# Optimization experiments

Hardware: AMD Instinct MI355X
Metric: run time of the kernel (lower is better)

Reference implementation:

```python
import math
import jax, jax.numpy as jnp
from jax import lax

D_MODEL = 1024
BATCH = 8
SEQ = 4096
DEPTH = 2

CHUNK = 64
SSD_HEADS = 16
SSD_HEAD_DIM = 64
SSD_INNER = SSD_HEADS * SSD_HEAD_DIM
SSD_GROUPS = 2
SSD_STATE = 128
SSD_CONV = 4
SSD_CHUNK = CHUNK
SSD_CONV_DIM = SSD_INNER + 2 * SSD_GROUPS * SSD_STATE
SGU_BLOCK = 128
SGU_GROUPS = 8
SGU_WIDTH = 1024
SGU_GROUP_DIM = SGU_WIDTH // SGU_GROUPS
EVEN_IN = SSD_INNER + SSD_CONV_DIM + SSD_HEADS + 2 * SGU_WIDTH
EVEN_MIX = SSD_INNER + SGU_WIDTH
DIFF_HEADS = 8
DIFF_HEAD_DIM = 64
DIFF_V_DIM = 2 * DIFF_HEAD_DIM
DIFF_QK = DIFF_HEADS * 2 * DIFF_HEAD_DIM
Q_BLOCK = 128
D_FF = 4 * D_MODEL
DEEPNORM_ALPHA = (2 * DEPTH) ** 0.25
DEEPNORM_BETA = (8 * DEPTH) ** -0.25
N_EVEN = (DEPTH + 1) // 2
N_ODD = DEPTH // 2
LN_EPS = 1e-5


def layer_norm(x, g, b):
    xf = x.astype(jnp.float32)
    mu = jnp.mean(xf, axis=-1, keepdims=True)
    var = jnp.mean(jnp.square(xf - mu), axis=-1, keepdims=True)
    y = (xf - mu) * lax.rsqrt(var + LN_EPS) * g.astype(jnp.float32) + b.astype(jnp.float32)
    return y.astype(x.dtype)


def rms_norm(x, w):
    xf = x.astype(jnp.float32)
    y = xf * lax.rsqrt(jnp.mean(jnp.square(xf), axis=-1, keepdims=True) + LN_EPS)
    return (y * w.astype(jnp.float32)).astype(x.dtype)


def causal_dwconv(x, w, b):
    c = x.shape[-1]
    y = lax.conv_general_dilated(x, w[:, None, :].astype(x.dtype), window_strides=(1,),
                                 padding=[(SSD_CONV - 1, 0)],
                                 dimension_numbers=('NWC', 'WIO', 'NWC'),
                                 feature_group_count=c)
    return y + b.astype(x.dtype)


def ssd_chunked_scan(x, dt, a, bm, cm):
    bsz, s, h, p = x.shape
    L = SSD_CHUNK
    nc = s // L
    g = SSD_GROUPS
    hg = h // g
    n = bm.shape[-1]
    xdt = (x * dt[..., None]).reshape(bsz, nc, L, g, hg, p)
    da = (dt * a).reshape(bsz, nc, L, g, hg)
    bm = bm.reshape(bsz, nc, L, g, n)
    cm = cm.reshape(bsz, nc, L, g, n)
    a_cs = jnp.cumsum(da, axis=2)
    causal = jnp.tril(jnp.ones((L, L), dtype=bool))
    seg = a_cs[:, :, :, None] - a_cs[:, :, None, :]
    decay = jnp.exp(jnp.where(causal[None, None, :, :, None, None], seg, -jnp.inf))
    cb = jnp.einsum('bctgn,bcsgn->bctsg', cm, bm)
    y_diag = jnp.einsum('bctsgh,bcsghp->bctghp', cb[..., None] * decay, xdt)
    state_decay = jnp.exp(a_cs[:, :, -1:] - a_cs)
    chunk_states = jnp.einsum('bclgn,bclgh,bclghp->bcghpn', bm, state_decay, xdt)
    chunk_decay = jnp.exp(a_cs[:, :, -1])

    def step(state, inp):
        s_c, d_c = inp
        return d_c[..., None, None] * state + s_c, state

    h0 = jnp.zeros((bsz, g, hg, p, n), jnp.float32)
    _, prev = lax.scan(step, h0, (jnp.moveaxis(chunk_states, 1, 0), jnp.moveaxis(chunk_decay, 1, 0)))
    prev = jnp.moveaxis(prev, 0, 1)
    y_off = jnp.einsum('bctgn,bcghpn,bctgh->bctghp', cm, prev, jnp.exp(a_cs))
    return (y_diag + y_off).reshape(bsz, s, h, p)


def ssd_mixer(z, xbc, dt_raw, conv_w, conv_b, dt_bias, a_log, d_skip, norm_w):
    bsz, s, _ = z.shape
    f32 = jnp.float32
    xbc = jax.nn.silu(causal_dwconv(xbc, conv_w, conv_b))
    xs, bm, cm = jnp.split(xbc, [SSD_INNER, SSD_INNER + SSD_GROUPS * SSD_STATE], axis=-1)
    xs = xs.astype(f32).reshape(bsz, s, SSD_HEADS, SSD_HEAD_DIM)
    bm = bm.astype(f32).reshape(bsz, s, SSD_GROUPS, SSD_STATE)
    cm = cm.astype(f32).reshape(bsz, s, SSD_GROUPS, SSD_STATE)
    dt = jax.nn.softplus(dt_raw.astype(f32) + dt_bias.astype(f32))
    a = -jnp.exp(a_log.astype(f32))
    y = ssd_chunked_scan(xs, dt, a, bm, cm) + xs * d_skip.astype(f32)[:, None]
    y = y.reshape(bsz, s, SSD_INNER) * jax.nn.silu(z.astype(f32))
    yg = y.reshape(bsz, s, SSD_GROUPS, SSD_INNER // SSD_GROUPS)
    yg = yg * lax.rsqrt(jnp.mean(jnp.square(yg), axis=-1, keepdims=True) + LN_EPS)
    y = yg.reshape(bsz, s, SSD_INNER) * norm_w.astype(f32)
    return y.astype(z.dtype)


def sgu_mixer(proj, ln_g, ln_b, w_s, b_s):
    bsz, s, _ = proj.shape
    u, v = jnp.split(jax.nn.gelu(proj, approximate=False), 2, axis=-1)
    v = layer_norm(v, ln_g, ln_b)
    nb = s // SGU_BLOCK
    v = v.reshape(bsz, nb, SGU_BLOCK, SGU_GROUPS, SGU_GROUP_DIM)
    cpos = jnp.arange(SGU_BLOCK) // CHUNK
    mask = cpos[:, None] >= cpos[None, :]
    w = jnp.where(mask[None], w_s, jnp.zeros_like(w_s))
    mixed = jnp.einsum('gts,bnsgc->bntgc', w, v) + b_s.T[None, None, :, :, None]
    return u * mixed.reshape(bsz, s, SGU_WIDTH)


def alibi_slopes(n_heads):
    return jnp.exp2(-8.0 * jnp.arange(1, n_heads + 1, dtype=jnp.float32) / n_heads)


def diff_attention(x, w_qkv, lq1, lk1, lq2, lk2, subln_w, w_out, lambda_init):
    bsz, s, _ = x.shape
    f32 = jnp.float32
    qkv = x @ w_qkv
    q, k, v = jnp.split(qkv, [DIFF_QK, 2 * DIFF_QK], axis=-1)
    q = q.reshape(bsz, s, DIFF_HEADS, 2, DIFF_HEAD_DIM)
    k = k.reshape(bsz, s, DIFF_HEADS, 2, DIFF_HEAD_DIM)
    v = v.reshape(bsz, s, DIFF_HEADS, DIFF_V_DIM)
    lam = (jnp.exp(jnp.sum(lq1.astype(f32) * lk1.astype(f32)))
           - jnp.exp(jnp.sum(lq2.astype(f32) * lk2.astype(f32))) + lambda_init)
    slopes = alibi_slopes(DIFF_HEADS)
    nb = s // Q_BLOCK
    qb = jnp.moveaxis(q.reshape(bsz, nb, Q_BLOCK, DIFF_HEADS, 2, DIFF_HEAD_DIM), 1, 0)
    k_pos = jnp.arange(s)
    scale = DIFF_HEAD_DIM ** -0.5

    def block(args):
        q_i, i = args
        q_pos = i * Q_BLOCK + jnp.arange(Q_BLOCK)
        sc = jnp.einsum('bqhmd,bkhmd->bhmqk', q_i, k, preferred_element_type=f32) * scale
        dist = jnp.abs(q_pos[:, None] - k_pos[None, :]).astype(f32)
        allowed = (k_pos[None, :] // CHUNK) <= (q_pos[:, None] // CHUNK)
        bias = jnp.where(allowed[None], -slopes[:, None, None] * dist[None], -jnp.inf)
        pr = jax.nn.softmax(sc + bias[None, :, None], axis=-1)
        attn = pr[:, :, 0] - lam * pr[:, :, 1]
        return jnp.einsum('bhqk,bkhe->bqhe', attn.astype(v.dtype), v)

    o = lax.map(block, (qb, jnp.arange(nb)))
    o = jnp.moveaxis(o, 0, 1).reshape(bsz, s, DIFF_HEADS, DIFF_V_DIM)
    o = rms_norm(o, subln_w) * (1.0 - lambda_init)
    return o.reshape(bsz, s, DIFF_HEADS * DIFF_V_DIM) @ w_out


def setup_inputs(seed: int = 0) -> dict:
    key = jax.random.key(seed)
    ks = jax.random.split(key, 28)
    f32 = jnp.float32

    def nrm(k, shape, sd):
        return sd * jax.random.normal(k, shape, f32)

    x = jax.random.normal(ks[0], (BATCH, SEQ, D_MODEL), f32)
    even_w_in = nrm(ks[1], (N_EVEN, D_MODEL, EVEN_IN), D_MODEL ** -0.5)
    even_conv_w = nrm(ks[2], (N_EVEN, SSD_CONV, SSD_CONV_DIM), SSD_CONV ** -0.5)
    even_conv_b = nrm(ks[3], (N_EVEN, SSD_CONV_DIM), 0.01)
    dt0 = jnp.exp(jax.random.uniform(ks[4], (N_EVEN, SSD_HEADS), f32, math.log(1e-3), math.log(1e-1)))
    even_dt_bias = dt0 + jnp.log(-jnp.expm1(-dt0))
    even_a_log = jnp.log(jax.random.uniform(ks[5], (N_EVEN, SSD_HEADS), f32, 1.0, 16.0))
    even_d = 1.0 + nrm(ks[6], (N_EVEN, SSD_HEADS), 0.1)
    even_ssd_norm_w = 1.0 + nrm(ks[7], (N_EVEN, SSD_INNER), 0.02)
    even_sgu_ln_g = 1.0 + nrm(ks[8], (N_EVEN, SGU_WIDTH), 0.02)
    even_sgu_ln_b = nrm(ks[9], (N_EVEN, SGU_WIDTH), 0.02)
    even_sgu_w = nrm(ks[10], (N_EVEN, SGU_GROUPS, SGU_BLOCK, SGU_BLOCK), 0.5 * SGU_BLOCK ** -0.5)
    even_sgu_b = 1.0 + nrm(ks[11], (N_EVEN, SGU_GROUPS, SGU_BLOCK), 0.02)
    even_w_out = nrm(ks[12], (N_EVEN, EVEN_MIX, D_MODEL), EVEN_MIX ** -0.5 * DEEPNORM_BETA)
    w_qk = nrm(ks[13], (N_ODD, D_MODEL, 2 * DIFF_QK), D_MODEL ** -0.5)
    w_v = nrm(ks[14], (N_ODD, D_MODEL, DIFF_HEADS * DIFF_V_DIM), D_MODEL ** -0.5 * DEEPNORM_BETA)
    odd_w_qkv = jnp.concatenate([w_qk, w_v], axis=-1)
    odd_lambda_q1 = nrm(ks[15], (N_ODD, DIFF_HEAD_DIM), 0.1)
    odd_lambda_k1 = nrm(ks[16], (N_ODD, DIFF_HEAD_DIM), 0.1)
    odd_lambda_q2 = nrm(ks[17], (N_ODD, DIFF_HEAD_DIM), 0.1)
    odd_lambda_k2 = nrm(ks[18], (N_ODD, DIFF_HEAD_DIM), 0.1)
    odd_subln_w = 1.0 + nrm(ks[19], (N_ODD, DIFF_V_DIM), 0.02)
    odd_w_out = nrm(ks[20], (N_ODD, DIFF_HEADS * DIFF_V_DIM, D_MODEL),
                    (DIFF_HEADS * DIFF_V_DIM) ** -0.5 * DEEPNORM_BETA)
    ln_mix_g = 1.0 + nrm(ks[21], (DEPTH, D_MODEL), 0.02)
    ln_mix_b = nrm(ks[22], (DEPTH, D_MODEL), 0.02)
    ln_ffn_g = 1.0 + nrm(ks[23], (DEPTH, D_MODEL), 0.02)
    ln_ffn_b = nrm(ks[24], (DEPTH, D_MODEL), 0.02)
    mlp_w_up = nrm(ks[25], (DEPTH, D_MODEL, D_FF), D_MODEL ** -0.5 * DEEPNORM_BETA)
    mlp_w_down = nrm(ks[26], (DEPTH, D_FF, D_MODEL), D_FF ** -0.5 * DEEPNORM_BETA)
    return {'x': x, 'even_w_in': even_w_in, 'even_conv_w': even_conv_w, 'even_conv_b': even_conv_b,
            'even_dt_bias': even_dt_bias, 'even_a_log': even_a_log, 'even_d': even_d,
            'even_ssd_norm_w': even_ssd_norm_w, 'even_sgu_ln_g': even_sgu_ln_g,
            'even_sgu_ln_b': even_sgu_ln_b, 'even_sgu_w': even_sgu_w, 'even_sgu_b': even_sgu_b,
            'even_w_out': even_w_out, 'odd_w_qkv': odd_w_qkv, 'odd_lambda_q1': odd_lambda_q1,
            'odd_lambda_k1': odd_lambda_k1, 'odd_lambda_q2': odd_lambda_q2, 'odd_lambda_k2': odd_lambda_k2,
            'odd_subln_w': odd_subln_w, 'odd_w_out': odd_w_out, 'ln_mix_g': ln_mix_g, 'ln_mix_b': ln_mix_b,
            'ln_ffn_g': ln_ffn_g, 'ln_ffn_b': ln_ffn_b, 'mlp_w_up': mlp_w_up, 'mlp_w_down': mlp_w_down}


def reference(x, even_w_in, even_conv_w, even_conv_b, even_dt_bias, even_a_log, even_d,
              even_ssd_norm_w, even_sgu_ln_g, even_sgu_ln_b, even_sgu_w, even_sgu_b, even_w_out,
              odd_w_qkv, odd_lambda_q1, odd_lambda_k1, odd_lambda_q2, odd_lambda_k2, odd_subln_w,
              odd_w_out, ln_mix_g, ln_mix_b, ln_ffn_g, ln_ffn_b, mlp_w_up, mlp_w_down):
    h = x
    split_pts = [SSD_INNER, SSD_INNER + SSD_CONV_DIM, SSD_INNER + SSD_CONV_DIM + SSD_HEADS]
    for l in range(DEPTH):
        i = l // 2
        if l % 2 == 0:
            proj = h @ even_w_in[i]
            z, xbc, dt_raw, sgu_in = jnp.split(proj, split_pts, axis=-1)
# ... rest of the reference not shown
```

## Files before the change

### kernel.hip

```cpp
#include <hip/hip_runtime.h>
#include <hip/hip_cooperative_groups.h>
#include <cstdio>
#include <cstdint>
namespace cg = cooperative_groups;
#define LAS __attribute__((address_space(3)))
namespace pg8 {
#define PG8_LAS __attribute__((address_space(3)))
typedef unsigned short bf16_t;
typedef short bf16x8 __attribute__((ext_vector_type(8)));
typedef float f32x4 __attribute__((ext_vector_type(4)));
typedef unsigned u32x4 __attribute__((ext_vector_type(4)));
constexpr int BM = 256, BK = 64, HALF = 128, HTB = HALF * BK * 2  , STAGE_BYTES = 8 * HTB, NXCD = 8, WGM = 8;

__host__ __device__ __forceinline__ int lds_byte(int r, int c) { const int st = (r >> 4) * 2 + (c >> 5), rr = r & 15, cc = c & 31, ob = rr * 64 + cc * 2; return st * 1024 + (ob ^ (((ob >> 9) & 1) << 5)); }
__host__ __device__ __forceinline__ void stage_rc(int b, int& R, int& C) { const int st = b / 1024, sb = b % 1024, swz = sb ^ (((sb >> 9) & 1) << 5); R = (st >> 1) * 16 + swz / 64; C = (st & 1) * 32 + (swz % 64) / 2; }
__host__ __device__ __forceinline__ int perm32(int rho) { const int n = rho >> 4, i = rho & 15; return 8 * (i >> 2) + 4 * n + (i & 3); }

struct Unit { int pm, pn; };
struct Gemm { const bf16_t* A; const bf16_t* Bt; int M, N, K; };

struct StaticOrder {
    int nM, nN, nwg, G, c;
    __host__ __device__ void init(int M, int N, int G_, int c_) { nM = M / BM; nN = N / BM; nwg = nM * nN; G = G_; c = c_; }
    __host__ __device__ bool next(int i, Unit& u) const {
// ... 325 lines not shown
    return v;
}
__device__ __forceinline__ float sigmoidf_(float x) { return 1.0f / (1.0f + __expf(-x)); }
#define MFMA16(a, b, c) __builtin_amdgcn_mfma_f32_16x16x32_bf16((a), (b), (c), 0, 0, 0)
#define MFMA32(a, b, c) __builtin_amdgcn_mfma_f32_32x32x16_bf16((a), (b), (c), 0, 0, 0)

__device__ __forceinline__ void tr_item(const float* W, int ld, int c0, bf16_t* WT, int K, int row0, float scale, LAS float* scr, int kb, int nb, int lane) {
    const int k0 = 64 * kb, n0 = 32 * nb;
#pragma unroll 8
    for (int i = 0; i < 32; ++i) { const int kk = 2 * i + (lane >> 5); scr[kk * 33 + (lane & 31)] = W[(size_t)(k0 + kk) * ld + c0 + n0 + (lane & 31)] * scale; }
    asm volatile("s_waitcnt lgkmcnt(0)" ::: "memory");
    const int c = lane & 7;
#pragma unroll
    for (int j = 0; j < 4; ++j) { const int n = (lane >> 3) + 8 * j; const LAS float* s = scr + (8 * c) * 33 + n;
        u32x4 o; o.x = pk2(s[0 * 33], s[1 * 33]); o.y = pk2(s[2 * 33], s[3 * 33]); o.z = pk2(s[4 * 33], s[5 * 33]); o.w = pk2(s[6 * 33], s[7 * 33]);
        *(u32x4*)(WT + (size_t)(row0 + n0 + n) * K + k0 + 8 * c) = o; }
    asm volatile("s_waitcnt lgkmcnt(0)" ::: "memory");
}
struct P0Args { const float *x, *w_in, *w_out0, *w_up, *w_dn, *w_qkv, *w_o1, *sgu_w; unsigned char* ws; };
__device__ __forceinline__ void p0_prologue(LAS unsigned char* lds, const P0Args& a, int G) {
    const int tid = threadIdx.x, lane = tid & 63, wid = __builtin_amdgcn_readfirstlane(tid >> 6);
    LAS float* scr = (LAS float*)(lds + wid * 16384);
    const int gw = blockIdx.x * NWAVES + wid, NGW = G * NWAVES;
    bf16_t* WIN = (bf16_t*)(a.ws + WS_WIN);
#define TR_MAT(src, ld, c0, ncols, dst, K, row0, scale) { const int nblk = (ncols) / 32, nit = ((K) / 64) * nblk; \
        if (r < nit) { tr_item((src), (ld), (c0), (dst), (K), (row0), (scale), scr, r / nblk, r % nblk, lane); continue; } r -= nit; }
    constexpr int NIT = 16 * 80 + 16 * 64 + 32 * 32 + 2 * (16 * 128) + 2 * (64 * 32) + 16 * 32 + 16 * 32 + 16 * 32 + 16 * 32;
    for (int it = gw; it < NIT; it += NGW) {
        int r = it;
        TR_MAT(a.w_in, 4624, 0, 2560, WIN, 1024, 0, 1.f)
        TR_MAT(a.w_in, 4624, 2576, 2048, WIN, 1024, 2560, 1.f)
        TR_MAT(a.w_out0, 1024, 0, 1024, (bf16_t*)(a.ws + WS_WOUT0), 2048, 0, 1.f)
        TR_MAT(a.w_up, 4096, 0, 4096, (bf16_t*)(a.ws + WS_WUP0), 1024, 0, 1.f)
        TR_MAT(a.w_up + (size_t)1024 * 4096, 4096, 0, 4096, (bf16_t*)(a.ws + WS_WUP1), 1024, 0, 1.f)
        TR_MAT(a.w_dn, 1024, 0, 1024, (bf16_t*)(a.ws + WS_WDN0), 4096, 0, 1.f)
        TR_MAT(a.w_dn + (size_t)4096 * 1024, 1024, 0, 1024, (bf16_t*)(a.ws + WS_WDN1), 4096, 0, 1.f)
        TR_MAT(a.w_qkv, 3072, 0, 1024, (bf16_t*)(a.ws + WS_WQK), 1024, 0, QSCALE)
        TR_MAT(a.w_qkv, 3072, 1024, 1024, (bf16_t*)(a.ws + WS_WQK), 1024, 1024, 1.f)
        TR_MAT(a.w_qkv, 3072, 2048, 1024, (bf16_t*)(a.ws + WS_WV), 1024, 0, 1.f)
        TR_MAT(a.w_o1, 1024, 0, 1024, (bf16_t*)(a.ws + WS_WO1), 1024, 0, 1.f)
    }
#undef TR_MAT
    const size_t gt = (size_t)blockIdx.x * NTHR + tid, NGT = (size_t)G * NTHR;
    for (size_t i = gt; i < (size_t)256 * 1024; i += NGT) { const int n = (int)(i >> 10), k = (int)(i & 1023);
        WIN[(size_t)(4608 + n) * 1024 + k] = n < 16 ? f2bf(a.w_in[(size_t)k * 4624 + 2560 + n]) : (bf16_t)0; }
    bf16_t* SW = (bf16_t*)(a.ws + WS_SGUW);
    for (size_t i = gt; i < (size_t)8 * 128 * 128; i += NGT) { const int s = (int)(i & 127), t = (int)((i >> 7) & 127);
        SW[i] = ((t >> 6) >= (s >> 6)) ? f2bf(a.sgu_w[i]) : (bf16_t)0; }
    bf16_t* XB = (bf16_t*)(a.ws + WS_XB);
    for (size_t i = gt; i < (size_t)M * DM / 8; i += NGT) { const f32x4 v0 = *(const f32x4*)(a.x + i * 8), v1 = *(const f32x4*)(a.x + i * 8 + 4);
        u32x4 o; o.x = pk2(v0[0], v0[1]); o.y = pk2(v0[2], v0[3]); o.z = pk2(v1[0], v1[1]); o.w = pk2(v1[2], v1[3]); *(u32x4*)(XB + i * 8) = o; }
}

__device__ __forceinline__ void ln_phase(float* buf, bf16_t* xb, const float* g, const float* b, int G) {
    const int tid = threadIdx.x, lane = tid & 63, wid = tid >> 6;
    const int gw = blockIdx.x * NWAVES + wid, NGW = G * NWAVES;
    f32x4 gv[4], bv[4];
#pragma unroll
    for (int j = 0; j < 4; ++j) { gv[j] = *(const f32x4*)(g + lane * 4 + 256 * j); bv[j] = *(const f32x4*)(b + lane * 4 + 256 * j); }
    for (int m = gw; m < M; m += NGW) {
        float* row = buf + (size_t)m * DM + lane * 4;
        f32x4 v[4]; float s = 0.f;
#pragma unroll
        for (int j = 0; j < 4; ++j) { v[j] = *(const f32x4*)(row + 256 * j); s += (v[j][0] + v[j][1]) + (v[j][2] + v[j][3]); }
        const float mean = wave_sum(s) * (1.f / DM); float s2 = 0.f;
#pragma unroll
        for (int j = 0; j < 4; ++j) { v[j] = v[j] - mean; s2 += (v[j][0] * v[j][0] + v[j][1] * v[j][1]) + (v[j][2] * v[j][2] + v[j][3] * v[j][3]); }
        const float rstd = 1.f / sqrtf(wave_sum(s2) * (1.f / DM) + LN_EPS);
        bf16_t* xr = xb + (size_t)m * DM + lane * 4;
#pragma unroll
        for (int j = 0; j < 4; ++j) { const f32x4 o = v[j] * rstd * gv[j] + bv[j]; *(f32x4*)(row + 256 * j) = o;
            u32x2 w; w.x = pk2(o[0], o[1]); w.y = pk2(o[2], o[3]); *(u32x2*)(xr + 256 * j) = w; }
    }
}

struct SsdArgs { const bf16_t* XBC; const float* DT; bf16_t* Y; const float *conv_w, *conv_b, *dt_bias, *a_log, *d_skip; };
__device__ __forceinline__ void ssd_load(u32x4 (&raw)[7], const bf16_t* XBC, int b, int c, int rr, int colg) {
#pragma unroll
    for (int i = 0; i < 7; ++i) { const int tr = c * 64 + 4 * rr - 3 + i;
        raw[i] = tr >= 0 ? *(const u32x4*)(XBC + (size_t)(b * SEQ + tr) * 1536 + colg) : (u32x4){0u, 0u, 0u, 0u}; }
}
__device__ __forceinline__ void ssd_conv_task(const u32x4 (&raw)[7], int cgi, int rr, const float (&wj)[4], LAS float* CW, LAS bf16_t* Bs, LAS bf16_t* Cs, LAS bf16_t* BsT,
                                              LAS bf16_t* xT, LAS bf16_t* xwT, LAS float* xs) {
    u32x4 pack[4];
#pragma unroll
    for (int ep = 0; ep < 4; ++ep) {
        float i0[7], i1[7];
#pragma unroll
        for (int i = 0; i < 7; ++i) { const unsigned u = raw[i][ep]; i0[i] = bflo(u); i1[i] = bfhi(u); }
        const int lc = cgi * 8 + 2 * ep;
        float w0[5], w1[5];
#pragma unroll
        for (int k = 0; k < 5; ++k) { w0[k] = CW[k * 288 + lc]; w1[k] = CW[k * 288 + lc + 1]; }
        float o0[4], o1[4];
#pragma unroll
        for (int j = 0; j < 4; ++j) { float a = w0[4], c = w1[4];
#pragma unroll
            for (int k = 0; k < 4; ++k) { a += w0[k] * i0[j + k]; c += w1[k] * i1[j + k]; }
            o0[j] = a * sigmoidf_(a); o1[j] = c * sigmoidf_(c); }
#pragma unroll
        for (int j = 0; j < 4; ++j) pack[j][ep] = pk2(o0[j], o1[j]);
        if (cgi < 4) {
            const int p = cgi * 8 + 2 * ep;
#pragma unroll
            for (int j = 0; j < 4; ++j) { xs[(4 * rr + j) * 33 + p] = o0[j]; xs[(4 * rr + j) * 33 + p + 1] = o1[j]; }
            *(LAS u32x2*)(xT + p * 72 + 4 * rr) = (u32x2){pk2(o0[0], o0[1]), pk2(o0[2], o0[3])};
            *(LAS u32x2*)(xT + (p + 1) * 72 + 4 * rr) = (u32x2){pk2(o1[0], o1[1]), pk2(o1[2], o1[3])};
            *(LAS u32x2*)(xwT + p * 72 + 4 * rr) = (u32x2){pk2(o0[0] * wj[0], o0[1] * wj[1]), pk2(o0[2] * wj[2], o0[3] * wj[3])};
            *(LAS u32x2*)(xwT + (p + 1) * 72 + 4 * rr) = (u32x2){pk2(o1[0] * wj[0], o1[1] * wj[1]), pk2(o1[2] * wj[2], o1[3] * wj[3])};
        } else if (cgi < 20) {
            const int n = (cgi - 4) * 8 + 2 * ep;
            *(LAS u32x2*)(BsT + n * 72 + 4 * rr) = (u32x2){pk2(o0[0], o0[1]), pk2(o0[2], o0[3])};
            *(LAS u32x2*)(BsT + (n + 1) * 72 + 4 * rr) = (u32x2){pk2(o1[0], o1[1]), pk2(o1[2], o1[3])};
        }
    }
    if (cgi >= 4 && cgi < 20) {
#pragma unroll
        for (int j = 0; j < 4; ++j) *(LAS u32x4*)(Bs + (4 * rr + j) * 136 + (cgi - 4) * 8) = pack[j];
    } else if (cgi >= 20) {
#pragma unroll
        for (int j = 0; j < 4; ++j) *(LAS u32x4*)(Cs + (4 * rr + j) * 136 + (cgi - 20) * 8) = pack[j];
    }
}
__device__ __forceinline__ void ssd_phase(LAS unsigned char* lds, const SsdArgs& A, int G) {
    const int tid = threadIdx.x, lane = tid & 63, wid = __builtin_amdgcn_readfirstlane(tid >> 6), l15 = lane & 15, quad = lane >> 4;
    LAS float* CW = (LAS float*)(lds);
    LAS float* DTS = (LAS float*)(lds + 6144);
    LAS bf16_t* Bs = (LAS bf16_t*)(lds + 8192);
    LAS bf16_t* Cs = Bs + 64 * 136;
    LAS bf16_t* BsT = Cs + 64 * 136;
    LAS bf16_t* xT = BsT + 128 * 72;
    LAS bf16_t* xwT = xT + 32 * 72;
    LAS bf16_t* Lm = xwT + 32 * 72;
    LAS bf16_t* St = Lm + 64 * 72;
    LAS float* xs = (LAS float*)(St + 32 * 136);
    for (int item = blockIdx.x; item < 256; item += G) {
        const int b = item >> 5, h = (item >> 1) & 15, ph = item & 1, g = h >> 3;
        __syncthreads();
        for (int idx = tid; idx < 5 * 288; idx += NTHR) { const int k = idx / 288, lc = idx % 288;
            const int col = lc < 32 ? h * 64 + ph * 32 + lc : (lc < 160 ? 1024 + g * 128 + (lc - 32) : 1280 + g * 128 + (lc - 160));
            CW[idx] = k < 4 ? A.conv_w[k * 1536 + col] : A.conv_b[col]; }
        for (int idx = tid; idx < 32 * 136 / 2; idx += NTHR) ((LAS unsigned*)St)[idx] = 0u;
        const float a_h = -__expf(A.a_log[h]), dtb = A.dt_bias[h], Dh = A.d_skip[h];
        const int cg0 = tid % 36, rr0 = tid / 36, cg1 = (tid + 512) % 36, rr1 = (tid + 512) / 36;
        const int colg0 = cg0 < 4 ? h * 64 + ph * 32 + cg0 * 8 : (cg0 < 20 ? 1024 + g * 128 + (cg0 - 4) * 8 : 1280 + g * 128 + (cg0 - 20) * 8);
        const int colg1 = cg1 < 4 ? h * 64 + ph * 32 + cg1 * 8 : (cg1 < 20 ? 1024 + g * 128 + (cg1 - 4) * 8 : 1280 + g * 128 + (cg1 - 20) * 8);
        u32x4 raw0[7], raw1[7]; float dtraw;
        ssd_load(raw0, A.XBC, b, 0, rr0, colg0);
        if (tid < 64) ssd_load(raw1, A.XBC, b, 0, rr1, colg1);
        dtraw = A.DT[(size_t)(b * SEQ + lane) * 16 + h];
        f32x4 state[2]; state[0] = (f32x4){0.f, 0.f, 0.f, 0.f}; state[1] = (f32x4){0.f, 0.f, 0.f, 0.f};
        __syncthreads();
        for (int c = 0; c < 64; ++c) {
            const int rowbase = b * SEQ + c * 64;
            const float xdt = dtraw + dtb; const float dtv = xdt > 20.f ? xdt : log1pf(__expf(xdt));
            float acs = dtv * a_h;
#pragma unroll
            for (int off = 1; off < 64; off <<= 1) { const float t = __shfl_up(acs, off); if (lane >= off) acs += t; }
            const float acs63 = __shfl(acs, 63);
            const float wl = dtv * __expf(acs63 - acs);
            if (wid == 0) { DTS[lane] = dtv; DTS[64 + lane] = acs; DTS[128 + lane] = __expf(acs); }
            float wj0[4], wj1[4];
#pragma unroll
            for (int j = 0; j < 4; ++j) { wj0[j] = __shfl(wl, (4 * rr0 + j) & 63); wj1[j] = __shfl(wl, (4 * rr1 + j) & 63); }
            ssd_conv_task(raw0, cg0, rr0, wj0, CW, Bs, Cs, BsT, xT, xwT, xs);
            if (tid < 64) ssd_conv_task(raw1, cg1, rr1, wj1, CW, Bs, Cs, BsT, xT, xwT, xs);
            __syncthreads();
            if (c < 63) { ssd_load(raw0, A.XBC, b, c + 1, rr0, colg0); if (tid < 64) ssd_load(raw1, A.XBC, b, c + 1, rr1, colg1);
                dtraw = A.DT[(size_t)(rowbase + 64 + lane) * 16 + h]; }
            { const int ti = wid & 3, sjb = (wid >> 2) * 2;
#pragma unroll
              for (int q = 0; q < 2; ++q) { const int sj = sjb + q; f32x4 acc = (f32x4){0.f, 0.f, 0.f, 0.f};
                if (sj <= ti) {
#pragma unroll
                    for (int kk = 0; kk < 4; ++kk) { const bf16x8 av = *(const LAS bf16x8*)(Cs + (16 * ti + l15) * 136 + kk * 32 + quad * 8);
                        const bf16x8 bv = *(const LAS bf16x8*)(Bs + (16 * sj + l15) * 136 + kk * 32 + quad * 8); acc = MFMA16(av, bv, acc); }
                }
                const int s = 16 * sj + l15; const float acs_s = DTS[64 + s], dt_s = DTS[s];
#pragma unroll
                for (int r = 0; r < 4; ++r) { const int t = 16 * ti + 4 * quad + r; const float acs_t = DTS[64 + t];
                    const float v = (s <= t) ? acc[r] * __expf(acs_t - acs_s) * dt_s : 0.f; Lm[t * 72 + s] = f2bf(v); } } }
            __syncthreads();
            { const int ti = wid & 3, pj = wid >> 2; f32x4 accd = (f32x4){0.f, 0.f, 0.f, 0.f}, acco = (f32x4){0.f, 0.f, 0.f, 0.f};
#pragma unroll
              for (int kk = 0; kk < 2; ++kk) { const bf16x8 av = *(const LAS bf16x8*)(Lm + (16 * ti + l15) * 72 + kk * 32 + quad * 8);
                  const bf16x8 bv = *(const LAS bf16x8*)(xT + (16 * pj + l15) * 72 + kk * 32 + quad * 8); accd = MFMA16(av, bv, accd); }
#pragma unroll
              for (int kk = 0; kk < 4; ++kk) { const bf16x8 av = *(const LAS bf16x8*)(Cs + (16 * ti + l15) * 136 + kk * 32 + quad * 8);
                  const bf16x8 bv = *(const LAS bf16x8*)(St + (16 * pj + l15) * 136 + kk * 32 + quad * 8); acco = MFMA16(av, bv, acco); }
              const int p = 16 * pj + l15;
#pragma unroll
              for (int r = 0; r < 4; ++r) { const int t = 16 * ti + 4 * quad + r; const float y = accd[r] + DTS[128 + t] * acco[r] + Dh * xs[t * 33 + p];
                  A.Y[(size_t)(rowbase + t) * 1024 + h * 64 + ph * 32 + p] = f2bf(y); } }
            const int pi = wid & 1, njb = (wid >> 1) * 2; const float dec = __expf(acs63);
#pragma unroll
            for (int q = 0; q < 2; ++q) { const int nj = njb + q; f32x4 acc = (f32x4){0.f, 0.f, 0.f, 0.f};
#pragma unroll
                for (int kk = 0; kk < 2; ++kk) { const bf16x8 av = *(const LAS bf16x8*)(xwT + (16 * pi + l15) * 72 + kk * 32 + quad * 8);
                    const bf16x8 bv = *(const LAS bf16x8*)(BsT + (16 * nj + l15) * 72 + kk * 32 + quad * 8); acc = MFMA16(av, bv, acc); }
                state[q] = state[q] * dec + acc; }
            __syncthreads();
#pragma unroll
            for (int q = 0; q < 2; ++q)
#pragma unroll
                for (int r = 0; r < 4; ++r) St[(16 * pi + 4 * quad + r) * 136 + 16 * (njb + q) + l15] = f2bf(state[q][r]);
        }
    }
}

struct MixArgs { const bf16_t *Y, *Z, *UV, *SW; bf16_t* MIX; const float *norm_w, *ln_g, *ln_b, *sgu_b; };
__device__ __forceinline__ void mix_phase(LAS unsigned char* lds, const MixArgs& A, int G) {
    const int tid = threadIdx.x, lane = tid & 63, wid = __builtin_amdgcn_readfirstlane(tid >> 6), l15 = lane & 15, quad = lane >> 4;
    LAS float* stats = (LAS float*)lds;
    LAS bf16_t* VnT0 = (LAS bf16_t*)(lds + 1024);
    for (int u = blockIdx.x; u < M / 128; u += G) {
        const int m0 = u * 128;
        __syncthreads();
        for (int rr = wid; rr < 128; rr += NWAVES) {
            const size_t m = (size_t)(m0 + rr);
#pragma unroll
            for (int gi = 0; gi < 2; ++gi) {
                const int col = gi * 512 + lane * 8;
                const u32x4 yv = *(const u32x4*)(A.Y + m * 1024 + col), zv = *(const u32x4*)(A.Z + m * 1024 + col);
                float v[8]; float ss = 0.f;
#pragma unroll
                for (int e = 0; e < 4; ++e) { const float z0 = bflo(zv[e]), z1 = bfhi(zv[e]); v[2 * e] = bflo(yv[e]) * z0 * sigmoidf_(z0); v[2 * e + 1] = bfhi(yv[e]) * z1 * sigmoidf_(z1);
                    ss += v[2 * e] * v[2 * e] + v[2 * e + 1] * v[2 * e + 1]; }
                const float rs = 1.f / sqrtf(wave_sum(ss) * (1.f / 512.f) + LN_EPS);
                const f32x4 w0 = *(const f32x4*)(A.norm_w + col), w1 = *(const f32x4*)(A.norm_w + col + 4);
                u32x4 o; o.x = pk2(v[0] * rs * w0[0], v[1] * rs * w0[1]); o.y = pk2(v[2] * rs * w0[2], v[3] * rs * w0[3]);
                o.z = pk2(v[4] * rs * w1[0], v[5] * rs * w1[1]); o.w = pk2(v[6] * rs * w1[2], v[7] * rs * w1[3]);
                *(u32x4*)(A.MIX + m * 2048 + col) = o;
            }
            { const bf16_t* vr = A.UV + m * 2048 + 1024;
              const u32x4 a0 = *(const u32x4*)(vr + lane * 8), a1 = *(const u32x4*)(vr + 512 + lane * 8);
              float v[16]; float s = 0.f;
#pragma unroll
              for (int e = 0; e < 4; ++e) { v[2 * e] = bflo(a0[e]); v[2 * e + 1] = bfhi(a0[e]); v[8 + 2 * e] = bflo(a1[e]); v[8 + 2 * e + 1] = bfhi(a1[e]); }
#pragma unroll
              for (int e = 0; e < 16; ++e) s += v[e];
              const float mean = wave_sum(s) * (1.f / 1024.f); float s2 = 0.f;
#pragma unroll
              for (int e = 0; e < 16; ++e) { const float d = v[e] - mean; s2 += d * d; }
              const float rstd = 1.f / sqrtf(wave_sum(s2) * (1.f / 1024.f) + LN_EPS);
              if (lane == 0) { stats[2 * rr] = mean; stats[2 * rr + 1] = rstd; } }
        }
        __syncthreads();
        for (int gi = 0; gi < 8; ++gi) {
            LAS bf16_t* buf = VnT0 + (gi & 1) * (128 * 136);
#pragma unroll
            for (int i = 0; i < 4; ++i) { const int task = tid + NTHR * i, s = task & 127, cgp = task >> 7;
                const u32x4 vv = *(const u32x4*)(A.UV + (size_t)(m0 + s) * 2048 + 1024 + gi * 128 + cgp * 8);
                const float mean = stats[2 * s], rstd = stats[2 * s + 1];
                const f32x4 g0 = *(const f32x4*)(A.ln_g + gi * 128 + cgp * 8), g1 = *(const f32x4*)(A.ln_g + gi * 128 + cgp * 8 + 4);
                const f32x4 b0 = *(const f32x4*)(A.ln_b + gi * 128 + cgp * 8), b1 = *(const f32x4*)(A.ln_b + gi * 128 + cgp * 8 + 4);
#pragma unroll
                for (int e = 0; e < 4; ++e) { const float gA = e < 2 ? g0[2 * e] : g1[2 * e - 4], gB = e < 2 ? g0[2 * e + 1] : g1[2 * e - 3];
                    const float bA = e < 2 ? b0[2 * e] : b1[2 * e - 4], bB = e < 2 ? b0[2 * e + 1] : b1[2 * e - 3];
                    buf[(cgp * 8 + 2 * e) * 136 + s] = f2bf((bflo(vv[e]) - mean) * rstd * gA + bA);
                    buf[(cgp * 8 + 2 * e + 1) * 136 + s] = f2bf((bfhi(vv[e]) - mean) * rstd * gB + bB); } }
            __syncthreads();
            bf16x8 af[4];
#pragma unroll
            for (int kk = 0; kk < 4; ++kk) af[kk] = *(const bf16x8*)(A.SW + (size_t)gi * 16384 + (16 * wid + l15) * 128 + kk * 32 + quad * 8);
            float bias[4];
#pragma unroll
            for (int r = 0; r < 4; ++r) bias[r] = A.sgu_b[gi * 128 + 16 * wid + 4 * quad + r];
#pragma unroll 2
            for (int cj = 0; cj < 8; ++cj) { f32x4 acc = (f32x4){0.f, 0.f, 0.f, 0.f};
#pragma unroll
                for (int kk = 0; kk < 4; ++kk) { const bf16x8 bv = *(const LAS bf16x8*)(buf + (16 * cj + l15) * 136 + kk * 32 + quad * 8); acc = MFMA16(af[kk], bv, acc); }
#pragma unroll
                for (int r = 0; r < 4; ++r) { const size_t m = (size_t)(m0 + 16 * wid + 4 * quad + r); const int c = gi * 128 + 16 * cj + l15;
                    const float uval = bf2f(A.UV[m * 2048 + c]); A.MIX[m * 2048 + 1024 + c] = f2bf(uval * (acc[r] + bias[r])); } }
        }
    }
}

struct AttnArgs { const bf16_t *QK, *VT; bf16_t* AO; const float *lq1, *lk1, *lq2, *lk2, *subw; };
__device__ __forceinline__ int crow(int i, int hh) { return (i & 3) + 8 * (i >> 2) + 4 * hh; }
__device__ __forceinline__ void attn_phase(LAS unsigned char* lds, const AttnArgs& A, int G) {
    const int tid = threadIdx.x, lane = tid & 63, wid = __builtin_amdgcn_readfirstlane(tid >> 6), r = lane & 31, hh = lane >> 5;
    const int map = wid & 1, rg = wid >> 1;
    const float lam = __expf(wave_sum(A.lq1[lane] * A.lk1[lane])) - __expf(wave_sum(A.lq2[lane] * A.lk2[lane])) + LAMBDA_INIT;
    LAS bf16_t* Kbuf = (LAS bf16_t*)lds;
    LAS bf16_t* Vbuf = (LAS bf16_t*)(lds + 34816);
    LAS float* wsf = (LAS float*)(lds + 71680) + wid * 64;
    LAS float* XCH = (LAS float*)lds + rg * 4096;
    for (int vb = blockIdx.x; vb < 256; vb += G) {
        const int bh = vb >> 2, b = bh >> 3, h = bh & 7, sx = vb & 3;
        const float slope2 = exp2f(-(float)(h + 1)) * LOG2E;
        const int rowb = b * SEQ;
        for (int ui = 0; ui < 8; ++ui) {
            const int qb = (ui & 1) ? 8 * (ui >> 1) + 7 - sx : 8 * (ui >> 1) + sx;
            const int q0 = qb * 128, qc = 2 * qb + (rg >> 1), T0 = 2 * qb + 1;
            bf16x8 qf[4];
#pragma unroll
            for (int s = 0; s < 4; ++s) qf[s] = *(const bf16x8*)(A.QK + (size_t)(rowb + q0 + 32 * rg + r) * 2048 + h * 128 + map * 64 + 16 * s + 8 * hh);
            f32x16 O[4];
#pragma unroll
            for (int db = 0; db < 4; ++db)
#pragma unroll
                for (int i = 0; i < 16; ++i) O[db][i] = 0.f;
            float m_run = -1e30f, l_run = 0.f;
            const int krow0 = tid >> 4, kcp = tid & 15, vd0 = tid >> 3, vcp = tid & 7;
            const bf16_t* ksrc = A.QK + (size_t)(rowb + krow0) * 2048 + 1024 + h * 128 + kcp * 8;
            const bf16_t* vsrc = A.VT + (size_t)(h * 128 + vd0) * M + rowb + vcp * 8;
            u32x4 kr0, kr1, vr0, vr1;
#define ATT_LOAD(kt) do { kr0 = *(const u32x4*)(ksrc + (size_t)((kt) * 64) * 2048); kr1 = *(const u32x4*)(ksrc + (size_t)((kt) * 64 + 32) * 2048); \
                          vr0 = *(const u32x4*)(vsrc + (kt) * 64); vr1 = *(const u32x4*)(vsrc + (size_t)64 * M + (kt) * 64); } while (0)
#define ATT_WRITE(bufi) do { *(LAS u32x4*)(Kbuf + (bufi) * (64 * 136) + krow0 * 136 + kcp * 8) = kr0; *(LAS u32x4*)(Kbuf + (bufi) * (64 * 136) + (krow0 + 32) * 136 + kcp * 8) = kr1; \
                             *(LAS u32x4*)(Vbuf + (bufi) * (128 * 72) + vd0 * 72 + vcp * 8) = vr0; *(LAS u32x4*)(Vbuf + (bufi) * (128 * 72) + (vd0 + 64) * 72 + vcp * 8) = vr1; } while (0)
            __syncthreads();
            ATT_LOAD(T0); ATT_WRITE(0);
            __syncthreads();
            int cur = 0;
            for (int kt = T0; kt >= 0; --kt) {
                if (kt > 0) ATT_LOAD(kt - 1);
                if (kt <= qc) {
                    const LAS bf16_t* Kb = Kbuf + cur * (64 * 136); const LAS bf16_t* Vb = Vbuf + cur * (128 * 72);
                    f32x16 sv[2];
#pragma unroll
                    for (int kb = 0; kb < 2; ++kb) {
#pragma unroll
                        for (int i = 0; i < 16; ++i) sv[kb][i] = 0.f;
#pragma unroll
                        for (int s = 0; s < 4; ++s) { const bf16x8 av = *(const LAS bf16x8*)(Kb + (32 * kb + r) * 136 + map * 64 + 16 * s + 8 * hh); sv[kb] = MFMA32(av, qf[s], sv[kb]); }
                    }
                    const float basef = (float)(q0 + 32 * rg + r - kt * 64 - 4 * hh);
                    float mx = -1e30f;
#pragma unroll
                    for (int kb = 0; kb < 2; ++kb)
#pragma unroll
                        for (int i = 0; i < 16; ++i) { const float cst = (float)(32 * kb + (i & 3) + 8 * (i >> 2)); const float v = sv[kb][i] - slope2 * fabsf(basef - cst); sv[kb][i] = v; mx = fmaxf(mx, v); }
                    mx = fmaxf(mx, __shfl_xor(mx, 32));
                    const float m_new = fmaxf(m_run, mx);
                    if (__any(m_new > m_run)) {
                        const float alpha = exp2f(m_run - m_new); l_run *= alpha; m_run = m_new;
                        if (hh == 0) wsf[r] = alpha;
#pragma unroll
                        for (int i = 0; i < 16; ++i) { const float al = wsf[crow(i, hh)];
#pragma unroll
                            for (int db = 0; db < 4; ++db) O[db][i] *= al; }
                    }
                    float ps = 0.f;
#pragma unroll
                    for (int kb = 0; kb < 2; ++kb)
#pragma unroll
                        for (int i = 0; i < 16; ++i) { const float p = exp2f(sv[kb][i] - m_run); sv[kb][i] = p; ps += p; }
                    l_run += ps;
#pragma unroll
                    for (int s2 = 0; s2 < 4; ++s2) { const int kb = s2 >> 1, hf = s2 & 1;
                        u32x4 pw; pw.x = pk2(sv[kb][8 * hf + 0], sv[kb][8 * hf + 1]); pw.y = pk2(sv[kb][8 * hf + 2], sv[kb][8 * hf + 3]);
                        pw.z = pk2(sv[kb][8 * hf + 4], sv[kb][8 * hf + 5]); pw.w = pk2(sv[kb][8 * hf + 6], sv[kb][8 * hf + 7]);
                        const bf16x8 pa = __builtin_bit_cast(bf16x8, pw);
#pragma unroll
                        for (int db = 0; db < 4; ++db) { const LAS bf16_t* vp = Vb + (32 * db + r) * 72 + 32 * kb + 16 * hf + 4 * hh;
                            const u32x2 lo = *(const LAS u32x2*)(vp), hi = *(const LAS u32x2*)(vp + 8);
                            u32x4 vw; vw.x = lo.x; vw.y = lo.y; vw.z = hi.x; vw.w = hi.y;
                            O[db] = MFMA32(pa, __builtin_bit_cast(bf16x8, vw), O[db]); } }
                }
                if (kt > 0) ATT_WRITE(cur ^ 1);
                __syncthreads();
                cur ^= 1;
            }
#undef ATT_LOAD
#undef ATT_WRITE
            const float l_tot = l_run + __shfl_xor(l_run, 32);
            if (hh == 0) wsf[32 + r] = 1.f / l_tot;
#pragma unroll
            for (int i = 0; i < 16; ++i) { const float li = wsf[32 + crow(i, hh)];
#pragma unroll
                for (int db = 0; db < 4; ++db) O[db][i] *= li; }
            if (map == 1) {
#pragma unroll
                for (int db = 0; db < 4; ++db)
#pragma unroll
                    for (int i = 0; i < 16; ++i) XCH[(db * 16 + i) * 64 + lane] = O[db][i];
            }
            __syncthreads();
            if (map == 0) {
                float ss[16];
#pragma unroll
                for (int i = 0; i < 16; ++i) { float a = 0.f;
#pragma unroll
                    for (int db = 0; db < 4; ++db) { const float o = O[db][i] - lam * XCH[(db * 16 + i) * 64 + lane]; O[db][i] = o; a += o * o; }
                    ss[i] = a; }
#pragma unroll
                for (int i = 0; i < 16; ++i) {
#pragma unroll
                    for (int o = 1; o < 32; o <<= 1) ss[i] += __shfl_xor(ss[i], o);
                    ss[i] = (1.f - LAMBDA_INIT) / sqrtf(ss[i] * (1.f / 128.f) + LN_EPS); }
#pragma unroll
                for (int db = 0; db < 4; ++db) { const float w = A.subw[32 * db + r];
#pragma unroll
                    for (int i = 0; i < 16; ++i) A.AO[(size_t)(rowb + q0 + 32 * rg + crow(i, hh)) * 1024 + h * 128 + 32 * db + r] = f2bf(O[db][i] * ss[i] * w); }
            }
        }
    }
}

struct Args { const float* in[26]; float* out; unsigned char* ws; int ph_lo, ph_hi; };
__global__ void __launch_bounds__(NTHR, 2) mega_fwd(Args args) {
    extern __shared__ __attribute__((aligned(16))) unsigned char lds_raw[];
    LAS unsigned char* lds = (LAS unsigned char*)lds_raw;
    cg::grid_group grid = cg::this_grid();
    const int G = gridDim.x;
    unsigned char* ws = args.ws;
    float* out = args.out;
    bf16_t* XB = (bf16_t*)(ws + WS_XB);
    bf16_t* MIX = (bf16_t*)(ws + WS_BIG);
    bf16_t* UV = (bf16_t*)(ws + WS_BIG + 128 * MiB);
    bf16_t* FF = (bf16_t*)(ws + WS_BIG);
    bf16_t* QK = (bf16_t*)(ws + WS_BIG);
    bf16_t* VT = (bf16_t*)(ws + WS_BIG + 128 * MiB);
    bf16_t* AO = (bf16_t*)(ws + WS_BIG + 192 * MiB);
    bf16_t* XBC = (bf16_t*)(ws + WS_XBC);
    float* DT = (float*)(ws + WS_DT);
    bf16_t* Zb = (bf16_t*)out;
    bf16_t* Yb = (bf16_t*)out + (size_t)M * 1024;
    const int lo = args.ph_lo, hi = args.ph_hi;
    if (threadIdx.x < 4) ((LAS unsigned*)(lds + LDS_BYTES - 16))[threadIdx.x] = 0u;
    __syncthreads();
    const XcdBarrier xbar = xcd_barrier_post((unsigned*)ws, (volatile LAS unsigned*)(lds + LDS_BYTES - 16));
#ifndef ONLY
#define EN(k) 1
#else
#define EN(k) ((ONLY)==(k))
#endif
#define IN(k) (EN(k) && lo <= (k) && (k) < hi)
#define SEAM(k) do { if ((k) + 1 < hi) { for (int rs_ = 0; rs_ < REP_SYNC; ++rs_) { if ((k) == 0) grid.sync(); else xcd_barrier(xbar); } } } while (0)
#define GEMM_RES(k, Aop, Wt, Kdim, rbase) if (IN(k)) { pg8::Gemm g{(Aop), (const bf16_t*)(ws + (Wt)), M, 1024, (Kdim)}; pg8::StaticOrder S; S.init(M, 1024, G, (int)blockIdx.x); \
        pg8::EpiRes E{(rbase), out, ALPHA}; pg8::gemm_phase<pg8::EpiRes, pg8::StaticOrder, true, true>(lds, g, S, E); SEAM(k); }
#define GEMM_UP(k, Wt) if (IN(k)) { pg8::Gemm g{XB, (const bf16_t*)(ws + (Wt)), M, 4096, 1024}; pg8::StaticOrder S; S.init(M, 4096, G, (int)blockIdx.x); \
        pg8::EpiPlain<2> E{FF, 4096}; pg8::gemm_phase<pg8::EpiPlain<2>, pg8::StaticOrder, true, true>(lds, g, S, E); SEAM(k); }
#define LNPH(k, gi, bi, l) if (IN(k)) { ln_phase(out, XB, args.in[gi] + (l) * 1024, args.in[bi] + (l) * 1024, G); SEAM(k); }
    if (IN(0)) { P0Args a{args.in[0], args.in[1], args.in[12], args.in[24], args.in[25], args.in[13], args.in[19], args.in[10], ws}; for (int rep = 0; rep < REP_P0; ++rep) p0_prologue(lds, a, G); SEAM(0); }
    if (IN(1)) { pg8::Gemm g{XB, (const bf16_t*)(ws + WS_WIN), M, 4864, 1024}; pg8::StaticOrder S; S.init(M, 4864, G, (int)blockIdx.x);
                 pg8::EpiInProj E{Zb, XBC, UV, DT}; pg8::gemm_phase<pg8::EpiInProj, pg8::StaticOrder, true, true>(lds, g, S, E); SEAM(1); }
    if (IN(2)) { SsdArgs a{XBC, DT, Yb, args.in[2], args.in[3], args.in[4], args.in[5], args.in[6]}; for (int rep = 0; rep < REP_SSD; ++rep) ssd_phase(lds, a, G); SEAM(2); }
    if (IN(3)) { MixArgs a{Yb, Zb, UV, (const bf16_t*)(ws + WS_SGUW), MIX, args.in[7], args.in[8], args.in[9], args.in[11]}; for (int rep = 0; rep < REP_MIX; ++rep) mix_phase(lds, a, G); SEAM(3); }
    GEMM_RES(4, MIX, WS_WOUT0, 2048, args.in[0])
    LNPH(5, 20, 21, 0)
    GEMM_UP(6, WS_WUP0)
    GEMM_RES(7, FF, WS_WDN0, 4096, out)
    LNPH(8, 22, 23, 0)
    if (IN(9)) { pg8::Gemm g{XB, (const bf16_t*)(ws + WS_WQK), M, 2048, 1024}; pg8::StaticOrder S; S.init(M, 2048, G, (int)blockIdx.x);
                 pg8::EpiPlain<0> E{QK, 2048}; pg8::gemm_phase<pg8::EpiPlain<0>, pg8::StaticOrder, true, true>(lds, g, S, E); SEAM(9); }
    if (IN(10)) { pg8::Gemm g{(const bf16_t*)(ws + WS_WV), XB, 1024, M, 1024}; pg8::StaticOrder S; S.init(1024, M, G, (int)blockIdx.x);
                 pg8::EpiPlain<0> E{VT, M}; pg8::gemm_phase<pg8::EpiPlain<0>, pg8::StaticOrder, true, true>(lds, g, S, E); SEAM(10); }
    if (IN(11)) { AttnArgs a{QK, VT, AO, args.in[14], args.in[15], args.in[16], args.in[17], args.in[18]}; for (int rep = 0; rep < REP_ATTN; ++rep) attn_phase(lds, a, G); SEAM(11); }
    GEMM_RES(12, AO, WS_WO1, 1024, out)
    LNPH(13, 20, 21, 1)
    GEMM_UP(14, WS_WUP1)
    GEMM_RES(15, FF, WS_WDN1, 4096, out)
    LNPH(16, 22, 23, 1)
}

extern "C" void kernel_launch(void* const* d_in, const int* in_sizes, int n_in, void* d_out, int out_size, void* d_ws, size_t ws_size, hipStream_t stream) {
    static int grid = 0;
    if (grid == 0) {
        if (n_in != 26 || out_size != M * DM || ws_size < WS_END) { fprintf(stderr, "kernel_launch: unexpected shapes (n_in %d out %d ws %zu)\n", n_in, out_size, ws_size); grid = -1; return; }
        int dev = 0, cus = 0, per_cu = 0;
        hipGetDevice(&dev); hipDeviceGetAttribute(&cus, hipDeviceAttributeMultiprocessorCount, dev);
        if (hipFuncSetAttribute((const void*)mega_fwd, hipFuncAttributeMaxDynamicSharedMemorySize, LDS_BYTES) != hipSuccess) { fprintf(stderr, "kernel_launch: hipFuncSetAttribute failed\n"); grid = -1; return; }
        if (hipOccupancyMaxActiveBlocksPerMultiprocessor(&per_cu, (const void*)mega_fwd, NTHR, LDS_BYTES) != hipSuccess || per_cu < 1) { fprintf(stderr, "kernel_launch: occupancy query gives %d\n", per_cu); per_cu = 1; }
        (void)hipGetLastError();
        grid = cus * (per_cu > 1 ? 1 : per_cu);
        if (grid <= 0) grid = 256;
    }
    if (grid < 0) return;
    Args a{};
    for (int i = 0; i < 26; ++i) a.in[i] = (const float*)d_in[i];
    a.out = (float*)d_out; a.ws = (unsigned char*)d_ws; a.ph_lo = 0; a.ph_hi = NPHASE;
    if (hipMemsetAsync(d_ws, 0, 16384, stream) != hipSuccess) { fprintf(stderr, "kernel_launch: memset failed\n"); return; }
    void* kargs[] = {&a};
    hipError_t e = hipLaunchCooperativeKernel((const void*)mega_fwd, dim3(grid), dim3(NTHR), kargs, LDS_BYTES, stream);
    if (e != hipSuccess) fprintf(stderr, "kernel_launch: cooperative launch failed: %s (grid %d)\n", hipGetErrorString(e), grid);
}
```

Before: 3.581 ms.

## Fold ALiBi bias into MFMA accumulator init and use lazy softmax rescaling

Seeds the score accumulator with the ALiBi bias minus the running max, so the MFMA adds QK on top of it. The absolute-distance term is corrected only on the diagonal tile with a min-based fix. Rescaling of the running max and output is skipped unless the new max exceeds a threshold of 6 (or on the diagonal tile), and the raw hardware exp2 replaces exp2f. The aim is fewer VALU ops per score element and fewer output rescales. In exchange, unnormalised exponents can grow up to 2^6, with some precision and overflow risk.

```diff
diff --git a/kernel.hip b/kernel.hip
--- a/kernel.hip
+++ b/kernel.hip
@@ -651,7 +651,7 @@
             for (int db = 0; db < 4; ++db)
 #pragma unroll
                 for (int i = 0; i < 16; ++i) O[db][i] = 0.f;
-            float m_run = -1e30f, l_run = 0.f;
+            float m_run = 0.f, l_run = 0.f;
             const int krow0 = tid >> 4, kcp = tid & 15, vd0 = tid >> 3, vcp = tid & 7;
             const bf16_t* ksrc = A.QK + (size_t)(rowb + krow0) * 2048 + 1024 + h * 128 + kcp * 8;
             const bf16_t* vsrc = A.VT + (size_t)(h * 128 + vd0) * M + rowb + vcp * 8;
@@ -669,34 +669,52 @@
                 if (kt <= qc) {
                     const LAS bf16_t* Kb = Kbuf + cur * (64 * 136); const LAS bf16_t* Vb = Vbuf + cur * (128 * 72);
                     f32x16 sv[2];
-#pragma unroll
-                    for (int kb = 0; kb < 2; ++kb) {
-#pragma unroll
-                        for (int i = 0; i < 16; ++i) sv[kb][i] = 0.f;
-#pragma unroll
-                        for (int s = 0; s < 4; ++s) { const bf16x8 av = *(const LAS bf16x8*)(Kb + (32 * kb + r) * 136 + map * 64 + 16 * s + 8 * hh); sv[kb] = MFMA32(av, qf[s], sv[kb]); }
-                    }
-                    const float basef = (float)(q0 + 32 * rg + r - kt * 64 - 4 * hh);
-                    float mx = -1e30f;
-#pragma unroll
-                    for (int kb = 0; kb < 2; ++kb)
-#pragma unroll
-                        for (int i = 0; i < 16; ++i) { const float cst = (float)(32 * kb + (i & 3) + 8 * (i >> 2)); const float v = sv[kb][i] - slope2 * fabsf(basef - cst); sv[kb][i] = v; mx = fmaxf(mx, v); }
-                    mx = fmaxf(mx, __shfl_xor(mx, 32));
-                    const float m_new = fmaxf(m_run, mx);
-                    if (__any(m_new > m_run)) {
-                        const float alpha = exp2f(m_run - m_new); l_run *= alpha; m_run = m_new;
-                        if (hh == 0) wsf[r] = alpha;
-#pragma unroll
-                        for (int i = 0; i < 16; ++i) { const float al = wsf[crow(i, hh)];
-#pragma unroll
-                            for (int db = 0; db < 4; ++db) O[db][i] *= al; }
+                    {
+                        float s2v = slope2; asm volatile("" : "+v"(s2v));
+                        const float dlane = (float)(q0 + 32 * rg + r - kt * 64 - 4 * hh);
+                        const float a_lane = -slope2 * dlane - m_run;
+#pragma unroll
+                        for (int kb = 0; kb < 2; ++kb) {
+#pragma unroll
+                            for (int i = 0; i < 16; ++i) sv[kb][i] = __builtin_fmaf(s2v, (float)(32 * kb + (i & 3) + 8 * (i >> 2)), a_lane);
+#pragma unroll
+                            for (int s = 0; s < 4; ++s) { const bf16x8 av = *(const LAS bf16x8*)(Kb + (32 * kb + r) * 136 + map * 64 + 16 * s + 8 * hh); sv[kb] = MFMA32(av, qf[s], sv[kb]); }
+                        }
+                        const bool diag = (kt == qc);
+                        if (diag) {
+                            const float s22 = 2.f * slope2;
+#pragma unroll
+                            for (int kb = 0; kb < 2; ++kb)
+#pragma unroll
+                                for (int i = 0; i < 16; ++i) sv[kb][i] = __builtin_fmaf(s22, fminf(dlane - (float)(32 * kb + (i & 3) + 8 * (i >> 2)), 0.f), sv[kb][i]);
+                        }
+                        float mx = -1e30f;
+#pragma unroll
+                        for (int kb = 0; kb < 2; ++kb)
+#pragma unroll
+                            for (int i = 0; i < 16; ++i) mx = fmaxf(mx, sv[kb][i]);
+                        mx = fmaxf(mx, __shfl_xor(mx, 32));
+                        if (diag || __any(mx > 6.0f)) {
+                            const float dl = diag ? mx : fmaxf(mx, 0.f); m_run += dl;
+                            const float alpha = __builtin_amdgcn_exp2f(-dl); l_run *= alpha;
+                            if (hh == 0) wsf[r] = alpha;
+#pragma unroll
+                            for (int kb = 0; kb < 2; ++kb)
+#pragma unroll
+                                for (int i = 0; i < 16; ++i) sv[kb][i] -= dl;
+                            if (!diag) {
+#pragma unroll
+                                for (int i = 0; i < 16; ++i) { const float al = wsf[crow(i, hh)];
+#pragma unroll
+                                    for (int db = 0; db < 4; ++db) O[db][i] *= al; }
+                            }
+                        }
                     }
                     float ps = 0.f;
 #pragma unroll
                     for (int kb = 0; kb < 2; ++kb)
 #pragma unroll
-                        for (int i = 0; i < 16; ++i) { const float p = exp2f(sv[kb][i] - m_run); sv[kb][i] = p; ps += p; }
+                        for (int i = 0; i < 16; ++i) { const float p = __builtin_amdgcn_exp2f(sv[kb][i]); sv[kb][i] = p; ps += p; }
                     l_run += ps;
 #pragma unroll
                     for (int s2 = 0; s2 < 4; ++s2) { const int kb = s2 >> 1, hf = s2 & 1;
```

New measurement: 3.394 ms. 5.2% less time.
